# Performance work log

Measured on AMD Instinct MI355X. Metric: run time of the kernel, lower is better.

Reference implementation:

```python
import jax, jax.numpy as jnp
from jax import lax

D_MODEL = 2048
BATCH = 2
SEQ = 4096
DEPTH = 2
DEC_BATCH = 8
DEC_SEQ = 8
PAST_LEN = 16384
PAGE_SIZE = 128

D_A = D_MODEL // 2
DH_A = 128
H_A = D_A // DH_A
D_B = D_MODEL - D_A
DH_B = 64
H_B = D_B // DH_B
LORA_W = 96
LORA_A = 96
LORA_G = 256
B_COLS = 3 * D_B + LORA_W + LORA_A + LORA_G
SPLIT_B = [D_B, 2 * D_B, 3 * D_B, 3 * D_B + LORA_W, 3 * D_B + LORA_W + LORA_A]
IN_COLS = 3 * D_A + B_COLS
POOL_WINDOWS = (2, 4, 8, 16)
N_POOL_GROUPS = len(POOL_WINDOWS)
G_POOL = D_MODEL // N_POOL_GROUPS
POOL_BUF = max(POOL_WINDOWS) - 1
D_FF = 4 * D_MODEL
N_AB = (DEPTH + 1) // 2
N_C = DEPTH // 2
Q_BLOCK = 128
EPS_RMS = 1e-6
EPS_LNX = 64e-5


def rms_norm(x, g):
    xf = x.astype(jnp.float32)
    y = xf * lax.rsqrt(jnp.mean(xf * xf, axis=-1, keepdims=True) + EPS_RMS)
    return (y * g.astype(jnp.float32)).astype(x.dtype)


def adaln(c, w_ada, b_ada):
    mod = jax.nn.silu(c) @ w_ada + b_ada
    return jnp.split(mod[:, None, :], 6, axis=-1)


def modulate(x, g, shift, scale):
    return rms_norm(x, g) * (1 + scale) + shift


def stick_breaking(q, q_pos, k, v, k_pos, bias):
    z = (jnp.einsum('bqhd,bkhd->bhqk', q, k).astype(jnp.float32) * (DH_A ** -0.5)
         + bias.astype(jnp.float32)[None, :, None, None])
    mask = k_pos[None, :] < q_pos[:, None]
    neg = jnp.where(mask, jax.nn.log_sigmoid(-z), 0.0)
    after = lax.cumsum(neg, axis=3, reverse=True) - neg
    w = jnp.where(mask, jnp.exp(jax.nn.log_sigmoid(z) + after), 0.0)
    return jnp.einsum('bhqk,bkhd->bqhd', w.astype(v.dtype), v)


def stick_breaking_prompt(q, k, v, bias):
    Bt, S = q.shape[:2]
    nb = S // Q_BLOCK
    pos = jnp.arange(S, dtype=jnp.int32)
    qb = q.reshape(Bt, nb, Q_BLOCK, H_A, DH_A).transpose(1, 0, 2, 3, 4)
    qpos = pos.reshape(nb, Q_BLOCK)
    out = lax.map(lambda blk: stick_breaking(blk[0], blk[1], k, v, pos, bias), (qb, qpos))
    return out.transpose(1, 0, 2, 3, 4).reshape(Bt, S, H_A, DH_A)


def make_attend(past, bias):
    if past is None:
        return lambda q, k, v: stick_breaking_prompt(q, k, v, bias)
    k_past, v_past = past

    def attend(q, k, v):
        n_past, T = k_past.shape[1], q.shape[1]
        kf = jnp.concatenate([k_past, k], axis=1)
        vf = jnp.concatenate([v_past, v], axis=1)
        q_pos = n_past + jnp.arange(T, dtype=jnp.int32)
        k_pos = jnp.arange(n_past + T, dtype=jnp.int32)
        return stick_breaking(q, q_pos, kf, vf, k_pos, bias)
    return attend


def rwkv7_scan(r, decay, k, v, kk, a, s0):
    def step(S, inp):
        r_t, w_t, k_t, v_t, kk_t, a_t = inp
        sa = jnp.einsum('bhvk,bhk->bhv', S, -kk_t)
        S = (S * w_t[:, :, None, :] + sa[..., None] * (kk_t * a_t)[:, :, None, :]
             + v_t[..., None] * k_t[:, :, None, :])
        return S, jnp.einsum('bhvk,bhk->bhv', S, r_t)
    xs = tuple(jnp.swapaxes(t, 0, 1) for t in (r, decay, k, v, kk, a))
    S, y = lax.scan(step, s0, xs)
    return jnp.swapaxes(y, 0, 1), S


def rwkv7_branch(pb, pb_prev, s0, W, i):
    Bt, T, _ = pb.shape
    f32 = jnp.float32
    heads = lambda t: t.reshape(Bt, T, H_B, DH_B)
    z = pb + W['mu_shift'][i] * (jnp.concatenate([pb_prev, pb[:, :-1]], axis=1) - pb)
    zr, zk, zv, zw, za, zg = jnp.split(z, SPLIT_B, axis=-1)
    w_log = -jax.nn.softplus(-(W['w0'][i] + jnp.tanh(zw) @ W['w_up'][i])) - 0.5
    decay = jnp.exp(-jnp.exp(w_log.astype(f32)))
    a = jax.nn.sigmoid(W['a0'][i] + za @ W['a_up'][i])
    g = jax.nn.sigmoid(zg) @ W['g_up'][i]
    kk = heads((zk * W['k_k'][i]).astype(f32))
    kk = kk * lax.rsqrt(jnp.sum(kk * kk, axis=-1, keepdims=True) + 1e-12)
    k = zk * (1 + (a - 1) * W['k_a'][i])
    r4, k4, v4, a4 = [heads(t.astype(f32)) for t in (zr, k, zv, a)]
    y, s_new = rwkv7_scan(r4, heads(decay), k4, v4, kk, a4, s0.astype(f32))
    mean = jnp.mean(y, axis=-1, keepdims=True)
    var = jnp.mean(jnp.square(y - mean), axis=-1, keepdims=True)
    y = ((y - mean) * lax.rsqrt(var + EPS_LNX)).reshape(Bt, T, D_B) * W['lnx_g'][i] + W['lnx_b'][i]
    bonus = jnp.sum(r4 * k4 * W['r_k'][i], axis=-1, keepdims=True) * v4
    y = y + bonus.reshape(Bt, T, D_B)
    return (y * g).astype(pb.dtype), s_new


def ab_mixer(h, attend, shift_prev, s0, W, i):
    Bt, T, _ = h.shape
    p = h @ W['w_in'][i]
    q = p[..., :D_A].reshape(Bt, T, H_A, DH_A)
    k = p[..., D_A:2 * D_A].reshape(Bt, T, H_A, DH_A)
    v = p[..., 2 * D_A:3 * D_A].reshape(Bt, T, H_A, DH_A)
    o_a = attend(q, k, v).reshape(Bt, T, D_A)
    pb = p[..., 3 * D_A:]
    o_b, s_new = rwkv7_branch(pb, shift_prev[:, None, :], s0, W, i)
    out = jnp.concatenate([o_a, o_b.astype(o_a.dtype)], axis=-1) @ W['w_out'][i]
    return out, k, v, pb[:, -1], s_new


def pool_mixer(ext, n_prev, pos0, w_pool, pool_scale):
    Bt, L, _ = ext.shape
    T = L - n_prev
    xf = ext.astype(jnp.float32)
    csum = jnp.concatenate([jnp.zeros_like(xf[:, :1]), jnp.cumsum(xf, axis=1)], axis=1)
    t_ext = jnp.arange(n_prev, L, dtype=jnp.int32)
    pos = pos0 + jnp.arange(T, dtype=jnp.int32)
    cur = xf[:, n_prev:]
    groups = []
    for gi, wlen in enumerate(POOL_WINDOWS):
        sl = slice(gi * G_POOL, (gi + 1) * G_POOL)
        lo = jnp.maximum(t_ext + 1 - wlen, 0)
        win = csum[:, t_ext + 1, sl] - csum[:, lo, sl]
        cnt = jnp.minimum(wlen, pos + 1).astype(jnp.float32)
        groups.append(win / cnt[None, :, None] - cur[..., sl])
    m = jnp.stack(groups, axis=2)
    y = jnp.einsum('btgc,gcd->btgd', m, w_pool.astype(jnp.float32)).reshape(Bt, T, D_MODEL)
    return (y * pool_scale).astype(ext.dtype)


def mlp(h, w1, w2):
    return jnp.square(jax.nn.relu(h @ w1)) @ w2


def trunk(x, c, pos0, past_kv, shift0, wkv0, pool0, W):
    ks, vs, wkvs, shifts, pools = [], [], [], [], []
    for l in range(DEPTH):
        mod = adaln(c, W['w_ada'][l], W['b_ada'][l])
        g = W['norm_g'][l]
        h = modulate(x, g[0], mod[0], mod[1])
        if l % 2 == 0:
            i = l // 2
            attend = make_attend(None if past_kv is None else past_kv[i], W['sb_bias'][i])
            out, k_new, v_new, sh, s_new = ab_mixer(h, attend, shift0[i], wkv0[i], W, i)
            ks.append(k_new)
            vs.append(v_new)
            shifts.append(sh)
            wkvs.append(s_new)
        else:
            j = l // 2
            ext = jnp.concatenate([pool0[j].astype(h.dtype), h], axis=1)
            out = pool_mixer(ext, pool0[j].shape[1], pos0, W['w_pool'][j], W['pool_scale'][j])
            pools.append(ext[:, -POOL_BUF:])
        x = x + mod[2] * rms_norm(out, g[1])
        h = modulate(x, g[2], mod[3], mod[4])
        x = x + mod[5] * rms_norm(mlp(h, W['w_mlp1'][l], W['w_mlp2'][l]), g[3])
    return (x, jnp.stack(ks, axis=1), jnp.stack(vs, axis=1), jnp.stack(wkvs, axis=0),
            jnp.stack(shifts, axis=0), jnp.stack(pools, axis=0))


def setup_inputs(seed: int = 0) -> dict:
    key = jax.random.key(seed)
    keys = iter(jax.random.split(key, 48))
    f32 = jnp.float32
    nrm = lambda shape, s: jax.random.normal(next(keys), shape, f32) * s
    n_pages = PAST_LEN // PAGE_SIZE
    n_used = DEC_BATCH * n_pages
    n_pool = n_used + (n_used + 3) // 4
    perm = jax.random.permutation(next(keys), n_pool)
    page_table = perm[:n_used].reshape(DEC_BATCH, n_pages).astype(jnp.int32)
    return {
        'x_prompt': nrm((BATCH, SEQ, D_MODEL), 1.0),
        'x_sample': nrm((DEC_BATCH, DEC_SEQ, D_MODEL), 1.0),
        'cache_k': nrm((n_pool, N_AB, PAGE_SIZE, H_A, DH_A), 1.0),
        'cache_v': nrm((n_pool, N_AB, PAGE_SIZE, H_A, DH_A), 1.0),
        'page_table': page_table,
        'state_wkv': nrm((N_AB, DEC_BATCH, H_B, DH_B, DH_B), 1.0),
        'state_shift': nrm((N_AB, DEC_BATCH, B_COLS), 1.0),
        'state_pool': nrm((N_C, DEC_BATCH, POOL_BUF, D_MODEL), 1.0),
        'c_prompt': nrm((BATCH, D_MODEL), 1.0),
        'c_sample': nrm((DEC_BATCH, D_MODEL), 1.0),
        'w_ada': nrm((DEPTH, D_MODEL, 6 * D_MODEL), 0.5 * D_MODEL ** -0.5),
        'b_ada': nrm((DEPTH, 6 * D_MODEL), 0.01),
        'norm_g': 1.0 + nrm((DEPTH, 4, D_MODEL), 0.05),
        'w_in': nrm((N_AB, D_MODEL, IN_COLS), D_MODEL ** -0.5),
        'w_out': nrm((N_AB, D_MODEL, D_MODEL), D_MODEL ** -0.5),
        'sb_bias': -6.0 + nrm((N_AB, H_A), 0.5),
        'mu_shift': jax.random.uniform(next(keys), (N_AB, B_COLS), f32),
        'w0': -1.0 + nrm((N_AB, D_B), 0.5),
        'w_up': nrm((N_AB, LORA_W, D_B), 0.1 * LORA_W ** -0.5),
        'a0': nrm((N_AB, D_B), 0.1),
        'a_up': nrm((N_AB, LORA_A, D_B), 0.1 * LORA_A ** -0.5),
        'g_up': nrm((N_AB, LORA_G, D_B), LORA_G ** -0.5),
        'k_k': 0.85 + nrm((N_AB, D_B), 0.05),
        'k_a': 1.0 + nrm((N_AB, D_B), 0.05),
        'r_k': nrm((N_AB, H_B, DH_B), 0.1),
        'lnx_g': 1.0 + nrm((N_AB, D_B), 0.05),
        'lnx_b': nrm((N_AB, D_B), 0.01),
        'w_pool': nrm((N_C, N_POOL_GROUPS, G_POOL, G_POOL), G_POOL ** -0.5),
        'pool_scale': 1.0 + nrm((N_C, D_MODEL), 0.1),
        'w_mlp1': nrm((DEPTH, D_MODEL, D_FF), D_MODEL ** -0.5),
        'w_mlp2': nrm((DEPTH, D_FF, D_MODEL), D_FF ** -0.5),
    }


def reference(x_prompt, x_sample, cache_k, cache_v, page_table, state_wkv, state_shift, state_pool,
              c_prompt, c_sample, w_ada, b_ada, norm_g, w_in, w_out, sb_bias, mu_shift, w0, w_up, a0,
              a_up, g_up, k_k, k_a, r_k, lnx_g, lnx_b, w_pool, pool_scale, w_mlp1, w_mlp2):
    W = {'w_ada': w_ada, 'b_ada': b_ada, 'norm_g': norm_g, 'w_in': w_in, 'w_out': w_out,
         'sb_bias': sb_bias, 'mu_shift': mu_shift, 'w0': w0, 'w_up': w_up, 'a0': a0, 'a_up': a_up,
         'g_up': g_up, 'k_k': k_k, 'k_a': k_a, 'r_k': r_k, 'lnx_g': lnx_g, 'lnx_b': lnx_b,
         'w_pool': w_pool, 'pool_scale': pool_scale, 'w_mlp1': w_mlp1, 'w_mlp2': w_mlp2}
    bp, bs = x_prompt.shape[0], x_sample.shape[0]
    shift0 = jnp.zeros((N_AB, bp, B_COLS), x_prompt.dtype)
    wkv0 = jnp.zeros((N_AB, bp, H_B, DH_B, DH_B), jnp.float32)
    pool0 = jnp.zeros((N_C, bp, 0, D_MODEL), x_prompt.dtype)
    y_prompt, k_p, v_p, wkv_p, sh_p, pool_p = trunk(x_prompt, c_prompt, 0, None, shift0, wkv0, pool0, W)
    past_len = page_table.shape[1] * PAGE_SIZE
    past_kv = [(cache_k[page_table, i].reshape(bs, past_len, H_A, DH_A),
                cache_v[page_table, i].reshape(bs, past_len, H_A, DH_A)) for i in range(N_AB)]
    y_sample, k_s, v_s, wkv_s, sh_s, pool_s = trunk(x_sample, c_sample, past_len, past_kv,
                                                    state_shift, state_wkv, state_pool, W)
    return (y_prompt, y_sample, k_p, v_p, k_s, v_s, wkv_p, wkv_s, sh_p, sh_s, pool_p, pool_s)
```

## Files before the change

### kernel.hip

```cpp
#include <hip/hip_runtime.h>
#include <cstdio>
#include <cstdint>
namespace pg8 {
#define PG8_LAS __attribute__((address_space(3)))
typedef unsigned short bf16_t;
typedef short bf16x8 __attribute__((ext_vector_type(8)));
typedef float f32x4 __attribute__((ext_vector_type(4)));
typedef unsigned u32x4 __attribute__((ext_vector_type(4)));
constexpr int BM = 256, BK = 64, HALF = 128, HTB = HALF * BK * 2  , STAGE_BYTES = 8 * HTB, NXCD = 8, WGM = 8;

__host__ __device__ __forceinline__ int lds_byte(int r, int c) { const int st = (r >> 4) * 2 + (c >> 5), rr = r & 15, cc = c & 31, ob = rr * 64 + cc * 2; return st * 1024 + (ob ^ (((ob >> 9) & 1) << 5)); }
__host__ __device__ __forceinline__ void stage_rc(int b, int& R, int& C) { const int st = b / 1024, sb = b % 1024, swz = sb ^ (((sb >> 9) & 1) << 5); R = (st >> 1) * 16 + swz / 64; C = (st & 1) * 32 + (swz % 64) / 2; }
__host__ __device__ __forceinline__ int perm32(int rho) { const int n = rho >> 4, i = rho & 15; return 8 * (i >> 2) + 4 * n + (i & 3); }

struct Unit { int pm, pn, kc; };
struct Gemm { const bf16_t* A; const bf16_t* Bt; int M, N, K, lda, ldb; };

struct StaticOrder {
    int nM, nN, nwg, G, c;
    __host__ __device__ void init(int M, int N, int G_, int c_) { nM = M / BM; nN = N / BM; nwg = nM * nN; G = G_; c = c_; }
    __host__ __device__ bool next(int i, Unit& u) const {
        const long L = (long)i * G + c; if (L >= nwg) return false;
        int wgid = (int)L; { const int q = nwg / NXCD, r = nwg % NXCD, xcd = wgid % NXCD, off = wgid / NXCD; wgid = (xcd < r ? xcd * (q + 1) : r * (q + 1) + (xcd - r) * q) + off; }
        const int nig = WGM * nN, gid = wgid / nig, fm = gid * WGM, gsz = (nM - fm) < WGM ? (nM - fm) : WGM;
// ... 396 lines not shown
    __device__ __forceinline__ float* outp() const { return ((float* const __attribute__((address_space(4)))*)__builtin_amdgcn_kernarg_segment_ptr())[N_IN]; }
    __device__ __forceinline__ unsigned char* wsp() const { return ((unsigned char* const __attribute__((address_space(4)))*)__builtin_amdgcn_kernarg_segment_ptr())[N_IN + 1]; }
};
template <int CTRL> __device__ __forceinline__ float dpp_f(float x) { return __builtin_bit_cast(float, __builtin_amdgcn_mov_dpp(__builtin_bit_cast(int, x), CTRL, 0xf, 0xf, true)); }
#define readlane_f(x, l) __builtin_bit_cast(float, __builtin_amdgcn_readlane(__builtin_bit_cast(int, (float)(x)), (l)))
__device__ __forceinline__ float wave_sum(float v) {
    v += dpp_f<0xB1>(v); v += dpp_f<0x4E>(v); v += dpp_f<0x141>(v); v += dpp_f<0x140>(v);
    auto s = __builtin_amdgcn_permlane16_swap(__float_as_uint(v), __float_as_uint(v), false, false);
    v = __uint_as_float(s[0]) + __uint_as_float(s[1]);
    auto t = __builtin_amdgcn_permlane32_swap(__float_as_uint(v), __float_as_uint(v), false, false);
    return __uint_as_float(t[0]) + __uint_as_float(t[1]);
}
__device__ __forceinline__ float sigmoidf_(float x) { return 1.f / (1.f + __expf(-x)); }
__device__ __forceinline__ float softplusf_(float x) { return fmaxf(x, 0.f) + log1pf(__expf(-fabsf(x))); }
__device__ __forceinline__ int mod_row(int r) { return r < NPR ? (r >> 12) : 2 + ((r - NPR) >> 3); }
#define WSP(T, off) ((T*)(F.wsp() + (off)))

struct CvtItem { const float* W; bf16* WT; int ldw, ldt, k0, n0; };
__device__ __forceinline__ void item_load(float (&tv)[32], const CvtItem& d, int lane) {
#pragma unroll
    for (int i = 0; i < 32; ++i) tv[i] = __builtin_nontemporal_load(d.W + (size_t)(d.k0 + 2 * i + (lane >> 5)) * d.ldw + d.n0 + (lane & 31));
}
__device__ __forceinline__ void item_store(const float (&tv)[32], const CvtItem& d, LAS float* scr, int lane) {
#pragma unroll
    for (int i = 0; i < 32; ++i) scr[(2 * i + (lane >> 5)) * 33 + (lane & 31)] = tv[i];
    LDS_WAIT(); asm volatile("" ::: "memory");
    const int c = lane & 7;
#pragma unroll
    for (int j = 0; j < 4; ++j) { const int n = (lane >> 3) + 8 * j; const LAS float* s = scr + (8 * c) * 33 + n;
        u32x4 o; o.x = cvt_pk_bf16(s[0 * 33], s[1 * 33]); o.y = cvt_pk_bf16(s[2 * 33], s[3 * 33]); o.z = cvt_pk_bf16(s[4 * 33], s[5 * 33]); o.w = cvt_pk_bf16(s[6 * 33], s[7 * 33]);
        *(GAS u32x4*)(d.WT + (size_t)(d.n0 + n) * d.ldt + d.k0 + 8 * c) = o; }
    LDS_WAIT(); asm volatile("" ::: "memory");
}
constexpr int IT_IN = 32 * 206, IT_OUT = 32 * 64, IT_W1 = 32 * 256, IT_W2 = 128 * 64, IT_PL = 8 * 16, NIT_ALL = IT_IN + IT_OUT + 2 * IT_W1 + 2 * IT_W2 + 4 * IT_PL;
__device__ __forceinline__ CvtItem item_decode(Ctx& F, int it) {
    int r = it; CvtItem d; int N;
    if (r < IT_IN) { d.W = F.in(I_WIN); d.WT = WSP(bf16, WS_WIN); N = INCOLS; d.ldt = DM; }
    else if ((r -= IT_IN) < IT_OUT) { d.W = F.in(I_WOUT); d.WT = WSP(bf16, WS_WOUT); N = DM; d.ldt = DM; }
    else if ((r -= IT_OUT) < 2 * IT_W1) { const int l = r / IT_W1; r -= l * IT_W1; d.W = F.in(I_W1) + (size_t)l * DM * DFF; d.WT = WSP(bf16, WS_W1) + (size_t)l * DFF * DM; N = DFF; d.ldt = DM; }
    else if ((r -= 2 * IT_W1) < 2 * IT_W2) { const int l = r / IT_W2; r -= l * IT_W2; d.W = F.in(I_W2) + (size_t)l * DFF * DM; d.WT = WSP(bf16, WS_W2) + (size_t)l * DM * DFF; N = DM; d.ldt = DFF; }
    else { r -= 2 * IT_W2; const int g = r / IT_PL; r -= g * IT_PL; d.W = F.in(I_WPOOL) + (size_t)g * 512 * 512; d.WT = WSP(bf16, WS_WPOOL) + (size_t)(g * 512) * DM + g * 512; N = 512; d.ldt = DM; }
    const int nblk = N / 32, kb = r / nblk, nb = r - kb * nblk;
    d.ldw = N; d.k0 = 64 * kb; d.n0 = 32 * nb; return d;
}
__device__ __forceinline__ void convert_run(Ctx& F, int first, int stride, int lim, LAS float* scr) {
    int it = first; if (it >= lim) return;
    float ta[32], tb[32]; CvtItem da = item_decode(F, it), db = da; item_load(ta, da, F.lane);
    for (;;) {
        const int i2 = it + stride; const bool h2 = i2 < lim; if (h2) { db = item_decode(F, i2); item_load(tb, db, F.lane); }
        item_store(ta, da, scr, F.lane); if (!h2) break;
        const int i3 = i2 + stride; const bool h3 = i3 < lim; if (h3) { da = item_decode(F, i3); item_load(ta, da, F.lane); }
        item_store(tb, db, scr, F.lane); if (!h3) break;
        it = i3; }
}
constexpr int NCVT = 40, N_HIDE = 24000;
__device__ __forceinline__ void phase_prologue(Ctx& F) {
    LAS float* scr = (LAS float*)(F.lds + F.wave * 16384);
    const int gw = F.vcu * NWAVES + F.wave, NGW = F.G * NWAVES;
    convert_run(F, gw, NGW, IT_IN, scr);
    if (F.G > NCVT + 8) convert_run(F, IT_IN + N_HIDE + gw, NGW, NIT_ALL, scr); else convert_run(F, IT_IN + gw, NGW, NIT_ALL, scr);
    for (int i = F.vcu * NTHR + F.tid; i < 3072 * 64; i += F.G * NTHR) {
        const int kc = i / 3072, n = i - kc * 3072, reg = n >> 10, nn = n & 1023;
        float v[8];
        if (reg == 0) {
#pragma unroll
            for (int j = 0; j < 8; ++j) { const int k = 8 * kc + j; v[j] = (k < 96) ? F.in(I_WUP)[(size_t)k * 1024 + nn] : 0.f; } }
        else if (reg == 1) {
#pragma unroll
            for (int j = 0; j < 8; ++j) { const int k = 8 * kc + j - 96; v[j] = (k >= 0 && k < 96) ? F.in(I_AUP)[(size_t)k * 1024 + nn] : 0.f; } }
        else {
#pragma unroll
            for (int j = 0; j < 8; ++j) { const int k = 8 * kc + j - 192; v[j] = (k >= 0 && k < 256) ? F.in(I_GUP)[(size_t)k * 1024 + nn] : 0.f; } }
        u32x4 o; o.x = cvt_pk_bf16(v[0], v[1]); o.y = cvt_pk_bf16(v[2], v[3]); o.z = cvt_pk_bf16(v[4], v[5]); o.w = cvt_pk_bf16(v[6], v[7]);
        *(GAS u32x4*)(WSP(bf16, WS_LWT) + (size_t)n * 512 + 8 * kc) = o;
    }
    __syncthreads();
    LAS float* sc = (LAS float*)F.lds;
    LAS float* part = (LAS float*)(F.lds + 81920);
    for (int i = F.tid; i < NMR * DM; i += NTHR) { const int r = i >> 11, k = i & 2047; const float c = r < 2 ? F.in(I_CP)[r * DM + k] : F.in(I_CS)[(r - 2) * DM + k]; sc[i] = c / (1.f + __expf(-c)); }
    __syncthreads();
    float* MOD = WSP(float, WS_MOD);
    float* MODP = WSP(float, WS_G);
    for (int u = F.vcu; u < 512; u += F.G) {
        const bool whole = u < 256; const int task = whole ? u : 256 + ((u - 256) >> 1), kh = whole ? 0 : (u - 256) & 1, klen = whole ? 256 : 128;
        const int l = task / 192, cb = (task - l * 192) * 64;
        const float* W = F.in(I_WADA) + (size_t)l * DM * 12288 + cb + F.lane;
        float acc[NMR];
#pragma unroll
        for (int r = 0; r < NMR; ++r) acc[r] = 0.f;
        const int kbeg = kh * 1024 + F.wave * klen;
        for (int k = kbeg; k < kbeg + klen; k += 16) {
            float wv[16];
#pragma unroll
            for (int j = 0; j < 16; ++j) wv[j] = __builtin_nontemporal_load(W + (size_t)(k + j) * 12288);
#pragma unroll
            for (int j = 0; j < 16; j += 4)
#pragma unroll
                for (int r = 0; r < NMR; ++r) { const f32x4 s = *(const LAS f32x4*)(sc + r * DM + k + j); acc[r] += (s.x * wv[j] + s.y * wv[j + 1]) + (s.z * wv[j + 2] + s.w * wv[j + 3]); }
        }
#pragma unroll
        for (int r = 0; r < NMR; ++r) part[(F.wave * NMR + r) * 64 + F.lane] = acc[r];
        __syncthreads();
        for (int i = F.tid; i < NMR * 64; i += NTHR) { const int r = i >> 6, c = i & 63; float s = 0.f;
#pragma unroll
            for (int w = 0; w < NWAVES; ++w) s += part[(w * NMR + r) * 64 + c];
            if (kh == 0) s += F.in(I_BADA)[l * 12288 + cb + c];
            if (whole) MOD[(size_t)(l * NMR + r) * 12288 + cb + c] = s; else MODP[((size_t)kh * NMR + r) * 8192 + (cb - 4096) + c] = s; }
        __syncthreads();
    }
}

struct Row { f32x4 v[8]; };
__device__ __forceinline__ void row_load(Row& R, const float* p, int lane) {
#pragma unroll
    for (int j = 0; j < 8; ++j) R.v[j] = *(const GAS f32x4*)(p + j * 256 + lane * 4);
}
__device__ __forceinline__ void row_load_bf16(Row& R, const bf16* p, int lane) {
#pragma unroll
    for (int j = 0; j < 8; ++j) { const u32x2 w = *(const GAS u32x2*)(p + j * 256 + lane * 4);
        R.v[j] = (f32x4){__uint_as_float(w.x << 16), __uint_as_float(w.x & 0xffff0000u), __uint_as_float(w.y << 16), __uint_as_float(w.y & 0xffff0000u)}; }
}
__device__ __forceinline__ float row_sumsq(const Row& R) { float s = 0.f;
#pragma unroll
    for (int j = 0; j < 8; ++j) s += (R.v[j].x * R.v[j].x + R.v[j].y * R.v[j].y) + (R.v[j].z * R.v[j].z + R.v[j].w * R.v[j].w);
    return wave_sum(s); }
__device__ __forceinline__ const float* x_in_row(Ctx& F, int r) { return r < NPR ? F.in(I_XP) + (size_t)r * DM : F.in(I_XS) + (size_t)(r - NPR) * DM; }
__device__ __forceinline__ void row_modulate(Row& H, const Row& X, float rstd, const float* g, const float* shift, const float* scale, int lane) {
#pragma unroll
    for (int j = 0; j < 8; ++j) { const int c = j * 256 + lane * 4; const f32x4 gg = *(const GAS f32x4*)(g + c), sh = *(const GAS f32x4*)(shift + c), sc = *(const GAS f32x4*)(scale + c);
        H.v[j] = X.v[j] * rstd * gg * (sc + 1.f) + sh; }
}
__device__ __forceinline__ void row_store_bf16(const Row& H, bf16* p, int lane) {
#pragma unroll
    for (int j = 0; j < 8; ++j) { u32x2 w; w.x = cvt_pk_bf16(H.v[j].x, H.v[j].y); w.y = cvt_pk_bf16(H.v[j].z, H.v[j].w); *(GAS u32x2*)(p + j * 256 + lane * 4) = w; }
}
__device__ __forceinline__ void row_store_f32(const Row& H, float* p, int lane) {
#pragma unroll
    for (int j = 0; j < 8; ++j) *(GAS f32x4*)(p + j * 256 + lane * 4) = H.v[j];
}
__device__ __forceinline__ void row_store_f32_nt(const Row& H, float* p, int lane) {
#pragma unroll
    for (int j = 0; j < 8; ++j) __builtin_nontemporal_store(H.v[j], (GAS f32x4*)(p + j * 256 + lane * 4));
}
struct RowB { u32x2 w[8]; };
__device__ __forceinline__ void rowb_load(RowB& R, const bf16* p, int lane) {
#pragma unroll
    for (int j = 0; j < 8; ++j) R.w[j] = *(const GAS u32x2*)(p + j * 256 + lane * 4);
}
__device__ __forceinline__ void rowb_cvt(Row& R, const RowB& B) {
#pragma unroll
    for (int j = 0; j < 8; ++j) R.v[j] = (f32x4){__uint_as_float(B.w[j].x << 16), __uint_as_float(B.w[j].x & 0xffff0000u), __uint_as_float(B.w[j].y << 16), __uint_as_float(B.w[j].y & 0xffff0000u)};
}
constexpr int PSET_FLOATS = 3 * DM;
static_assert(NSM == 64 && 3 * PSET_FLOATS * 4 <= RING_BYTES, "row phases: 8 workgroups x 8 waves take the sample rows; three parameter sets in LDS");
template <int KIND, int L> __device__ __forceinline__ void stage_row_params(Ctx& F) {
    const float* MOD = WSP(float, WS_MOD); const float* ng = F.in(I_NG) + (size_t)L * 4 * DM;
    const int nset = F.vcu < 8 ? 3 : 2;
#define RP_LD4(p) (*(const GAS f32x4*)(p))
    for (int i = F.tid; i < nset * (DM / 4); i += NTHR) {
        const int s = i >> 9, c = (i & 511) * 4, mr = s < 2 ? s : 2 + F.vcu;
        const float* m = MOD + (size_t)(L * NMR + mr) * 12288;
        f32x4 v0 = {0.f, 0.f, 0.f, 0.f}, v1 = v0, v2 = v0;
        if (KIND == 0) { v1 = RP_LD4(ng + c) * (RP_LD4(m + DM + c) + 1.f); v2 = RP_LD4(m + c); }
        else if (KIND == 1) { v0 = RP_LD4(m + 2 * DM + c) * RP_LD4(ng + DM + c); v1 = RP_LD4(ng + 2 * DM + c) * (RP_LD4(m + 4 * DM + c) + 1.f); v2 = RP_LD4(m + 3 * DM + c); }
        else { v0 = RP_LD4(m + 5 * DM + c) * RP_LD4(ng + 3 * DM + c);
               if (KIND == 2) { const float* m1 = MOD + (size_t)(1 * NMR + mr) * 12288; v1 = RP_LD4(F.in(I_NG) + (size_t)4 * DM + c) * (RP_LD4(m1 + DM + c) + 1.f); v2 = RP_LD4(m1 + c); } }
        LAS float* d = (LAS float*)F.lds + s * PSET_FLOATS + c;
        *(LAS f32x4*)d = v0; *(LAS f32x4*)(d + DM) = v1; *(LAS f32x4*)(d + 2 * DM) = v2;
    }
#undef RP_LD4
    __syncthreads();
}
__device__ __forceinline__ const LAS float* row_pset(Ctx& F, int r) { return (const LAS float*)F.lds + (r < NPR ? (r >> 12) : 2) * PSET_FLOATS; }
__device__ __forceinline__ void row_residual_l(Row& X, const Row& O, const LAS float* ps, int lane) {
    const float rstd = rsqrtf(row_sumsq(O) * (1.f / DM) + EPS_RMS);
#pragma unroll
    for (int j = 0; j < 8; ++j) { const f32x4 gt = *(const LAS f32x4*)(ps + j * 256 + lane * 4); X.v[j] = X.v[j] + gt * (O.v[j] * rstd); }
}
__device__ __forceinline__ void row_modulate_l(Row& H, const Row& X, const LAS float* ps, int lane) {
    const float rstd = rsqrtf(row_sumsq(X) * (1.f / DM) + EPS_RMS);
#pragma unroll
    for (int j = 0; j < 8; ++j) { const int c = j * 256 + lane * 4; const f32x4 a = *(const LAS f32x4*)(ps + DM + c), sh = *(const LAS f32x4*)(ps + 2 * DM + c); H.v[j] = X.v[j] * rstd * a + sh; }
}
__device__ __forceinline__ void phase_mod0(Ctx& F) {
    stage_row_params<0, 0>(F);
    const int gw = F.vcu * NWAVES + F.wave, NGW = F.G * NWAVES, samp = F.vcu < 8 ? NPR + F.vcu * 8 + F.wave : NTOK; bf16* Hb = WSP(bf16, WS_H);
    Row Xn; row_load(Xn, x_in_row(F, gw), F.lane);
    for (int r = gw; r < NPR; r += NGW) {
        Row X = Xn, H; const int rn = r + NGW, rp = rn < NPR ? rn : (samp < NTOK ? samp : r);
        row_load(Xn, x_in_row(F, rp), F.lane);
        row_modulate_l(H, X, row_pset(F, r), F.lane);
        row_store_bf16(H, Hb + (size_t)r * DM, F.lane);
    }
    if (samp < NTOK) { Row H; row_modulate_l(H, Xn, row_pset(F, samp), F.lane); row_store_bf16(H, Hb + (size_t)samp * DM, F.lane); }
}
__device__ __forceinline__ void row_residual(Row& X, const Row& O, const float* ga, const float* gate, int lane) {
    const float rstd = rsqrtf(row_sumsq(O) * (1.f / DM) + EPS_RMS);
#pragma unroll
    for (int j = 0; j < 8; ++j) { const int c = j * 256 + lane * 4; const f32x4 gg = *(const GAS f32x4*)(ga + c), gt = *(const GAS f32x4*)(gate + c); X.v[j] = X.v[j] + gt * (O.v[j] * rstd * gg); }
}
template <int NK> __device__ __forceinline__ void row_load_out(Ctx& F, Row& O, int r, int lane) {
    if (r < NPR) { const bf16* op = WSP(bf16, WS_OUT) + (size_t)r * DM;
#pragma unroll
        for (int j = 0; j < 8; ++j) { const u32x2 w = *(const GAS u32x2*)(op + j * 256 + lane * 4);
            O.v[j] = (f32x4){__uint_as_float(w.x << 16), __uint_as_float(w.x & 0xffff0000u), __uint_as_float(w.y << 16), __uint_as_float(w.y & 0xffff0000u)}; }
        return; }
    const float* pp = WSP(float, WS_PART) + (size_t)(r - NPR) * DM;
    row_load(O, pp, lane);
    for (int kc = 1; kc < NK; ++kc) { Row T; row_load(T, pp + (size_t)kc * 64 * DM, lane);
#pragma unroll
        for (int j = 0; j < 8; ++j) O.v[j] += T.v[j]; }
}
__device__ __forceinline__ f32x4 ld_bf4(const bf16* p) { const u32x2 w = *(const GAS u32x2*)p; return (f32x4){__uint_as_float(w.x << 16), __uint_as_float(w.x & 0xffff0000u), __uint_as_float(w.y << 16), __uint_as_float(w.y & 0xffff0000u)}; }
__device__ __forceinline__ void row_load_pool(Ctx& F, Row& O, int r, int lane) {
    if (r < NPR) { const int t = r & (SEQ - 1); const bf16* op = WSP(bf16, WS_OUT) + (size_t)r * DM + lane * 4;
#pragma unroll
        for (int j8 = 0; j8 < 8; ++j8) { constexpr int dummy = 0; (void)dummy; const int wlen = 2 << (j8 >> 1), n = (t + 1) < wlen ? (t + 1) : wlen;
            const f32x4 cur = ld_bf4(op + j8 * 256); f32x4 sum = cur;
            for (int j = 1; j < n; ++j) sum += ld_bf4(op + j8 * 256 - (size_t)j * DM);
            O.v[j8] = sum * (1.f / (float)n) - cur; }
    } else { const int rs = r - NPR, b = rs >> 3, t = rs & 7; const float* pp = WSP(float, WS_PART) + lane * 4;
#pragma unroll
        for (int j8 = 0; j8 < 8; ++j8) { const int wlen = 2 << (j8 >> 1); f32x4 cur = {0.f, 0.f, 0.f, 0.f}, sum = {0.f, 0.f, 0.f, 0.f};
            for (int j = 0; j < wlen; ++j) { const int tj = t - j, pr = tj >= 0 ? rs - j : 64 + b * PBUF + PBUF + tj;
                const f32x4 g = *(const GAS f32x4*)(pp + (size_t)pr * DM + j8 * 256) + *(const GAS f32x4*)(pp + (size_t)(256 + pr) * DM + j8 * 256);
                sum += g; if (j == 0) cur = g; }
            O.v[j8] = sum * (1.f / (float)wlen) - cur; }
    }
}
template <int L> __device__ __forceinline__ void phase_postmix(Ctx& F) {
    stage_row_params<1, L>(F);
    const int gw = F.vcu * NWAVES + F.wave, NGW = F.G * NWAVES, samp = F.vcu < 8 ? NPR + F.vcu * 8 + F.wave : NTOK;
    bf16* Hb = WSP(bf16, WS_H); bf16* XR = WSP(bf16, WS_XR); const bf16* OUTb = WSP(bf16, WS_OUT);
    Row Xf; RowB Xb, Ob;
    if (L == 0) { row_load(Xf, x_in_row(F, gw), F.lane); rowb_load(Ob, OUTb + (size_t)gw * DM, F.lane); } else rowb_load(Xb, XR + (size_t)gw * DM, F.lane);
    for (int r = gw; r < NPR; r += NGW) {
        Row X, O, H; const int rn = r + NGW, rp = rn < NPR ? rn : (samp < NTOK ? samp : r), ro = rn < NPR ? rn : r;
        if (L == 0) { X = Xf; rowb_cvt(O, Ob); row_load(Xf, x_in_row(F, rp), F.lane); rowb_load(Ob, OUTb + (size_t)ro * DM, F.lane); }
        else { rowb_cvt(X, Xb); rowb_load(Xb, XR + (size_t)rp * DM, F.lane); row_load_pool(F, O, r, F.lane); }
        const LAS float* ps = row_pset(F, r);
        row_residual_l(X, O, ps, F.lane);
        row_store_bf16(X, XR + (size_t)r * DM, F.lane);
        row_modulate_l(H, X, ps, F.lane);
        row_store_bf16(H, Hb + (size_t)r * DM, F.lane);
    }
    if (samp < NTOK) { Row X, O, H; if (L == 0) { X = Xf; row_load_out<8>(F, O, samp, F.lane); } else { rowb_cvt(X, Xb); row_load_pool(F, O, samp, F.lane); }
        const LAS float* ps = row_pset(F, samp);
        row_residual_l(X, O, ps, F.lane);
        row_store_bf16(X, XR + (size_t)samp * DM, F.lane);
        row_modulate_l(H, X, ps, F.lane);
        row_store_bf16(H, Hb + (size_t)samp * DM, F.lane); }
}
template <int L> __device__ __forceinline__ void phase_postmlp(Ctx& F) {
    stage_row_params<L == 0 ? 2 : 3, L>(F);
    const int gw = F.vcu * NWAVES + F.wave, NGW = F.G * NWAVES, samp = F.vcu < 8 ? NPR + F.vcu * 8 + F.wave : NTOK;
    bf16* XR = WSP(bf16, WS_XR); const bf16* OUTb = WSP(bf16, WS_OUT);
    RowB Xb, Ob; rowb_load(Xb, XR + (size_t)gw * DM, F.lane); rowb_load(Ob, OUTb + (size_t)gw * DM, F.lane);
    for (int r = gw; r < NPR; r += NGW) {
        Row X, O; const int rn = r + NGW, rp = rn < NPR ? rn : (samp < NTOK ? samp : r), ro = rn < NPR ? rn : r;
        rowb_cvt(X, Xb); rowb_cvt(O, Ob); rowb_load(Xb, XR + (size_t)rp * DM, F.lane); rowb_load(Ob, OUTb + (size_t)ro * DM, F.lane);
        const LAS float* ps = row_pset(F, r);
        row_residual_l(X, O, ps, F.lane);
        if (L == 0) {
            row_store_bf16(X, XR + (size_t)r * DM, F.lane);
            Row H; row_modulate_l(H, X, ps, F.lane);
            row_store_bf16(H, WSP(bf16, WS_H) + (size_t)r * DM, F.lane);
            const int t = r & (SEQ - 1); if (t >= SEQ - PBUF) row_store_f32(H, F.outp() + O_PLP + ((size_t)(r >> 12) * PBUF + (t - (SEQ - PBUF))) * DM, F.lane);
        } else row_store_f32_nt(X, F.outp() + O_YP + (size_t)r * DM, F.lane);
    }
    if (samp < NTOK) { Row X, O; rowb_cvt(X, Xb); row_load_out<32>(F, O, samp, F.lane);
        const LAS float* ps = row_pset(F, samp); const int rs = samp - NPR;
        row_residual_l(X, O, ps, F.lane);
        if (L == 0) {
            row_store_bf16(X, XR + (size_t)samp * DM, F.lane);
            Row H; row_modulate_l(H, X, ps, F.lane);
            row_store_bf16(H, WSP(bf16, WS_H) + (size_t)samp * DM, F.lane);
            row_store_f32(H, F.outp() + O_PLS + ((size_t)(rs >> 3) * PBUF + 7 + (rs & 7)) * DM, F.lane);
        } else row_store_f32_nt(X, F.outp() + O_YS + (size_t)rs * DM, F.lane); }
    if (L == 0) {
        const float* SP = F.in(I_SPOOL); bf16* Hb = WSP(bf16, WS_H);
        for (int i = F.vcu * NTHR + F.tid; i < DBAT * PBUF * 512; i += F.G * NTHR) { const int c4 = (i & 511) * 4, bi = i >> 9, b = bi / PBUF, k = bi - b * PBUF;
            const f32x4 v = *(const GAS f32x4*)(SP + (size_t)bi * DM + c4); u32x2 w; w.x = cvt_pk_bf16(v.x, v.y); w.y = cvt_pk_bf16(v.z, v.w);
            *(GAS u32x2*)(Hb + (size_t)(NTOK + bi) * DM + c4) = w;
            if (k >= 8) *(GAS f32x4*)(F.outp() + O_PLS + ((size_t)b * PBUF + (k - 8)) * DM + c4) = v; }
    }
}

__device__ __forceinline__ void phase_kv_prep(Ctx& F) {
    { const float* MODP = WSP(float, WS_G); float* MOD = WSP(float, WS_MOD);
      for (int i = F.vcu * NTHR + F.tid; i < NMR * 8192; i += F.G * NTHR) { const int r = i >> 13, c = i & 8191; MOD[(size_t)(1 * NMR + r) * 12288 + 4096 + c] = MODP[(size_t)r * 8192 + c] + MODP[((size_t)NMR + r) * 8192 + c]; } }
    const float* P = WSP(float, WS_P);
    for (int i = F.vcu * NTHR + F.tid; i < (NBATCH + DBAT) * BCOLS; i += F.G * NTHR) {
        const int b = i / BCOLS, c = i - b * BCOLS; const int r = b < NBATCH ? b * SEQ + SEQ - 1 : NPR + (b - NBATCH) * DSEQ + DSEQ - 1;
        F.outp()[(b < NBATCH ? O_SHP + (size_t)b * BCOLS : O_SHS + (size_t)(b - NBATCH) * BCOLS) + c] = (b < NBATCH && c < 3072) ? ldbf(WSP(bf16, WS_PBH) + (size_t)r * 3072 + c) : P[(size_t)r * PBLD + c];
    }
    { const int gw = F.vcu * NWAVES + F.wave, NGW = F.G * NWAVES; const float* mu = F.in(I_MU); bf16* LA = WSP(bf16, WS_LA);
      for (int r = gw; r < NTOK; r += NGW) {
        const float* pb = P + (size_t)r * PBLD; const float* prev; bool hp;
        if (r < NPR) { const int t = r & (SEQ - 1); hp = t > 0; prev = pb - PBLD; }
        else { const int rs = r - NPR, b = rs >> 3, t = rs & 7; hp = true; prev = t > 0 ? pb - PBLD : F.in(I_SSH) + (size_t)b * BCOLS; }
        float v[8];
        { const int c0 = 3072 + F.lane * 8; const bool act = F.lane < 56; const f32x4 z4 = {0.f, 0.f, 0.f, 0.f};
          f32x4 pa = z4, pc = z4, qa = z4, qc = z4, ma = z4, mc = z4;
          if (act) { pa = *(const GAS f32x4*)(pb + c0); pc = *(const GAS f32x4*)(pb + c0 + 4); ma = *(const GAS f32x4*)(mu + c0); mc = *(const GAS f32x4*)(mu + c0 + 4);
                     if (hp) { qa = *(const GAS f32x4*)(prev + c0); qc = *(const GAS f32x4*)(prev + c0 + 4); } }
          const f32x4 za = pa + ma * (qa - pa), zc = pc + mc * (qc - pc);
          const float kz = F.lane < 12 ? 2.f : 1.f;
#pragma unroll
          for (int j = 0; j < 8; ++j) { const float z = j < 4 ? za[j & 3] : zc[j & 3]; const float sg = 1.f / (1.f + __expf(-kz * z));
              v[j] = !act ? 0.f : (F.lane < 12 ? 2.f * sg - 1.f : (F.lane < 24 ? z : sg)); } }
        u32x4 o; o.x = cvt_pk_bf16(v[0], v[1]); o.y = cvt_pk_bf16(v[2], v[3]); o.z = cvt_pk_bf16(v[4], v[5]); o.w = cvt_pk_bf16(v[6], v[7]);
        *(GAS u32x4*)(LA + (size_t)r * 512 + F.lane * 8) = o;
      } }
}
__device__ __forceinline__ void phase_rwkv_prep(Ctx& F) {
    const float* P = WSP(float, WS_P); const float* LWO = WSP(float, WS_LWO);
    const int gw = F.vcu * NWAVES + F.wave, NGW = F.G * NWAVES;
    float* RWV = WSP(float, WS_RWV); float* SCL = WSP(float, WS_SCL);
    const float* mu = F.in(I_MU);
    for (int u = gw; u < NSM * 4; u += NGW) {
        const int r = NPR + (u >> 2), hq = u & 3;
        const float* pb = P + (size_t)r * PBLD; const float* prev; const bool hp = true;
        { const int rs = r - NPR, b = rs >> 3, t = rs & 7; prev = t > 0 ? pb - PBLD : F.in(I_SSH) + (size_t)b * BCOLS; }
        const float* lw = LWO + (size_t)r * 3072;
        float pr[4], pk[4], pv[4], qr_[4], qk[4], qv[4], lwl[4], lal[4], lgl[4];
#pragma unroll
        for (int i = 0; i < 4; ++i) { const int col = (hq * 4 + i) * 64 + F.lane;
            pr[i] = pb[col]; pk[i] = pb[1024 + col]; pv[i] = pb[2048 + col];
            qr_[i] = hp ? prev[col] : 0.f; qk[i] = hp ? prev[1024 + col] : 0.f; qv[i] = hp ? prev[2048 + col] : 0.f;
            lwl[i] = lw[col]; lal[i] = lw[1024 + col]; lgl[i] = lw[2048 + col]; }
#pragma unroll
        for (int i = 0; i < 4; ++i) { const int h = hq * 4 + i, col = h * 64 + F.lane;
            const float zr = pr[i] + mu[col] * (qr_[i] - pr[i]), zk = pk[i] + mu[1024 + col] * (qk[i] - pk[i]), zv = pv[i] + mu[2048 + col] * (qv[i] - pv[i]);
            const float wl = F.in(I_W0)[col] + lwl[i], al = F.in(I_A0)[col] + lal[i], gl = lgl[i];
            const float wlog = -softplusf_(-wl) - 0.5f, decay = __expf(-__expf(wlog));
            const float a = sigmoidf_(al);
            const float kkr = zk * F.in(I_KK)[col], kk = kkr * rsqrtf(wave_sum(kkr * kkr) + 1e-12f);
            const float k = zk * (1.f + (a - 1.f) * F.in(I_KA)[col]);
            const float bb = kk * a;
            const float bonus = wave_sum(zr * k * F.in(I_RK)[col]), beta = wave_sum(bb * zr), kappa = wave_sum(k * zr);
            float* base = RWV + ((size_t)r * HB + h) * 512;
            base[F.lane] = decay; base[64 + F.lane] = kk; base[128 + F.lane] = bb; base[192 + F.lane] = k; base[256 + F.lane] = zr; base[320 + F.lane] = zv; base[384 + F.lane] = decay * zr;
            if (F.lane == 0) { float* s_ = SCL + ((size_t)r * HB + h) * 4; s_[0] = beta; s_[1] = kappa; s_[2] = bonus; s_[3] = 0.f; }
        }
    }
}

namespace sba {
typedef short bf16x8 __attribute__((ext_vector_type(8)));
typedef short s16x4 __attribute__((ext_vector_type(4)));
typedef float f32x16 __attribute__((ext_vector_type(16)));
constexpr int SHM = 16384, LDQ = 1024;
#define SB_KSWZ(row, colB) ((row) * 256 + ((colB) ^ (((row) & 7) << 4)))
#define SB_SBAR() __builtin_amdgcn_sched_barrier(0)
__device__ __forceinline__ int v_st(int k, int c) { const int kk = (k & ~0xC) | ((k & 4) << 1) | ((k & 8) >> 1); return ((kk >> 3) * 4 + (c >> 5)) * 512 + ((kk & 7) * 32 + (c & 31)) * 2; }
__device__ __forceinline__ int v_rd_base(int lane) { return ((lane & 3) << 3) | (((lane >> 2) & 3) << 6) | (((lane >> 4) & 1) << 5) | (((lane >> 5) & 1) << 8); }
__device__ __forceinline__ int crow(int r, int hi) { return (r & 3) + 8 * (r >> 2) + 4 * hi; }
__device__ __forceinline__ void qkt(f32x16& p0, f32x16& p1, const char* Kt, int r32, int hi, const bf16x8* qr) {
    p0 = f32x16{}; p1 = f32x16{};
    const char* kb[4];
#pragma unroll
    for (int dd = 0; dd < 4; ++dd) kb[dd] = Kt + SB_KSWZ(r32, (dd * 16 + hi * 8) * 2);
#pragma unroll
    for (int d0 = 0; d0 < 8; ++d0) { const char* a = kb[d0 & 3] + (d0 >> 2) * 128;
        const bf16x8 b0 = *reinterpret_cast<const bf16x8*>(a);
        const bf16x8 b1 = *reinterpret_cast<const bf16x8*>(a + 32 * 256);
        p0 = __builtin_amdgcn_mfma_f32_32x32x16_bf16(b0, qr[d0], p0, 0, 0, 0);
        p1 = __builtin_amdgcn_mfma_f32_32x32x16_bf16(b1, qr[d0], p1, 0, 0, 0); }
}
__device__ __forceinline__ void pv_tile(f32x16* o, int vb0, bf16x8 pa0, bf16x8 pa1, bf16x8 pa2, bf16x8 pa3) {
#define SB_TRRD(dst, off) asm volatile("ds_read_b64_tr_b16 %0, %1 offset:%2" : "=&v"(dst) : "v"(vb0), "i"(off) : "memory")
#define SB_PV_D0(d0) do { s16x4 l0, l1, l2, l3, h0, h1, h2, h3; constexpr int b_ = (d0) * 512; \
        SB_TRRD(l0, b_); SB_TRRD(h0, b_ + 2048); SB_TRRD(l1, b_ + 4096); SB_TRRD(h1, b_ + 6144); SB_TRRD(l2, b_ + 8192); SB_TRRD(h2, b_ + 10240); SB_TRRD(l3, b_ + 12288); SB_TRRD(h3, b_ + 14336); \
        asm volatile("s_waitcnt lgkmcnt(0)" ::: "memory"); SB_SBAR(); \
        o[d0] = __builtin_amdgcn_mfma_f32_32x32x16_bf16(pa0, (bf16x8){l0[0], l0[1], l0[2], l0[3], h0[0], h0[1], h0[2], h0[3]}, o[d0], 0, 0, 0); \
        o[d0] = __builtin_amdgcn_mfma_f32_32x32x16_bf16(pa1, (bf16x8){l1[0], l1[1], l1[2], l1[3], h1[0], h1[1], h1[2], h1[3]}, o[d0], 0, 0, 0); \
        o[d0] = __builtin_amdgcn_mfma_f32_32x32x16_bf16(pa2, (bf16x8){l2[0], l2[1], l2[2], l2[3], h2[0], h2[1], h2[2], h2[3]}, o[d0], 0, 0, 0); \
        o[d0] = __builtin_amdgcn_mfma_f32_32x32x16_bf16(pa3, (bf16x8){l3[0], l3[1], l3[2], l3[3], h3[0], h3[1], h3[2], h3[3]}, o[d0], 0, 0, 0); } while (0)
    SB_PV_D0(0); SB_PV_D0(1); SB_PV_D0(2); SB_PV_D0(3);
#undef SB_PV_D0
#undef SB_TRRD
}
__device__ __forceinline__ float swap_other(float x, int hi) {
    auto rr = __builtin_amdgcn_permlane32_swap(__float_as_uint(x), __float_as_uint(x), false, false);
    return __uint_as_float(hi ? rr[0] : rr[1]);
}
template <bool MASK> __device__ __forceinline__ void sb_weights(f32x16& p0, f32x16& p1, float& carry, float C2, float b2, int dq, int hi) {
    float T[8];
#pragma unroll
    for (int g = 0; g < 8; ++g) {
        float iv[4], be[4];
#pragma unroll
        for (int k = 0; k < 4; ++k) { const int r = (g & 3) * 4 + k; const float s = g < 4 ? p0[r] : p1[r];
            const float z2 = fminf(fmaf(s, C2, b2), 64.f), e = __builtin_amdgcn_exp2f(z2), i_ = __builtin_amdgcn_rcpf(1.f + e); float b_ = e * i_, ii = i_;
            if (MASK) { const int c = (r & 3) + 8 * (r >> 2) + (g < 4 ? 0 : 32); const bool vis = c < dq; ii = vis ? ii : 1.f; b_ = vis ? b_ : 0.f; }
            iv[k] = ii; be[k] = b_; }
        const float ex2 = iv[3], ex1 = iv[2] * iv[3], ex0 = iv[1] * ex1; T[g] = iv[0] * ex0;
        const float w0 = be[0] * ex0, w1 = be[1] * ex1, w2 = be[2] * ex2, w3 = be[3];
        if (g < 4) { p0[(g & 3) * 4 + 0] = w0; p0[(g & 3) * 4 + 1] = w1; p0[(g & 3) * 4 + 2] = w2; p0[(g & 3) * 4 + 3] = w3; }
        else { p1[(g & 3) * 4 + 0] = w0; p1[(g & 3) * 4 + 1] = w1; p1[(g & 3) * 4 + 2] = w2; p1[(g & 3) * 4 + 3] = w3; }
    }
    float suf = carry;
#pragma unroll
    for (int g = 7; g >= 0; --g) {
        const float To = swap_other(T[g], hi);
        const float E = hi ? suf : suf * To;
#pragma unroll
        for (int k = 0; k < 4; ++k) { if (g < 4) p0[(g & 3) * 4 + k] *= E; else p1[(g & 3) * 4 + k] *= E; }
        suf = suf * (T[g] * To);
    }
    carry = suf;
}
__device__ __forceinline__ void pack_p(const f32x16& p0, const f32x16& p1, bf16x8& pa0, bf16x8& pa1, bf16x8& pa2, bf16x8& pa3) {
#define SB_PK4(P, B_, OUT) do { unsigned a0 = cvt_pk_bf16(P[B_ + 0], P[B_ + 1]), a1 = cvt_pk_bf16(P[B_ + 2], P[B_ + 3]); \
        unsigned b0 = cvt_pk_bf16(P[B_ + 4], P[B_ + 5]), b1 = cvt_pk_bf16(P[B_ + 6], P[B_ + 7]); \
        auto r0 = __builtin_amdgcn_permlane32_swap(a0, b0, false, false); auto r1 = __builtin_amdgcn_permlane32_swap(a1, b1, false, false); \
        u32x4 w = {r0[0], r1[0], r0[1], r1[1]}; OUT = *reinterpret_cast<bf16x8*>(&w); } while (0)
    SB_PK4(p0, 0, pa0); SB_PK4(p0, 8, pa1); SB_PK4(p1, 0, pa2); SB_PK4(p1, 8, pa3);
#undef SB_PK4
}
__device__ __forceinline__ void attn_half(Ctx& F, int bh, int x, int half) {
    const int tid = F.tid, wid = F.wave, lane = F.lane, r32 = lane & 31, hi = lane >> 5, b = bh >> 3, h = bh & 7;
    const bf16* Qg = WSP(bf16, WS_QB) + (size_t)(b * SEQ + 256 * x) * LDQ + h * 128;
// ... 824 lines not shown
```

Baseline: 2.169 ms.

## Spread sample-row split-K reduction across 64 workgroups with wave-parallel LDS gather

The 64 sample rows were handled by 8 workgroups with one wave per row, and each wave serially summed all split-K partials (8 or 32) in row_load_out. Now each of 64 workgroups owns one sample row: all 8 waves each load and sum a slice of the partials, write them into LDS, and wave 0 adds the slices and finishes the residual/modulate work. Parameter staging is extended so every one of these workgroups holds its sample's modulation set. The cost is an extra __syncthreads and more LDS, and the reduction now also runs in workgroups that otherwise only handle prompt rows.

```diff
diff --git a/kernel.hip b/kernel.hip
--- a/kernel.hip
+++ b/kernel.hip
@@ -572,13 +572,13 @@
     for (int j = 0; j < 8; ++j) R.v[j] = (f32x4){__uint_as_float(B.w[j].x << 16), __uint_as_float(B.w[j].x & 0xffff0000u), __uint_as_float(B.w[j].y << 16), __uint_as_float(B.w[j].y & 0xffff0000u)};
 }
 constexpr int PSET_FLOATS = 3 * DM;
-static_assert(NSM == 64 && 3 * PSET_FLOATS * 4 <= RING_BYTES, "row phases: 8 workgroups x 8 waves take the sample rows; three parameter sets in LDS");
+static_assert(NSM == 64 && 3 * PSET_FLOATS * 4 + 7 * DM * 4 <= RING_BYTES, "row phases: 8 workgroups x 8 waves take the sample rows; three parameter sets in LDS");
 template <int KIND, int L> __device__ __forceinline__ void stage_row_params(Ctx& F) {
     const float* MOD = WSP(float, WS_MOD); const float* ng = F.in(I_NG) + (size_t)L * 4 * DM;
-    const int nset = F.vcu < 8 ? 3 : 2;
+    const int nset = F.vcu < 64 ? 3 : 2;
 #define RP_LD4(p) (*(const GAS f32x4*)(p))
     for (int i = F.tid; i < nset * (DM / 4); i += NTHR) {
-        const int s = i >> 9, c = (i & 511) * 4, mr = s < 2 ? s : 2 + F.vcu;
+        const int s = i >> 9, c = (i & 511) * 4, mr = s < 2 ? s : 2 + (F.vcu >> 3);
         const float* m = MOD + (size_t)(L * NMR + mr) * 12288;
         f32x4 v0 = {0.f, 0.f, 0.f, 0.f}, v1 = v0, v2 = v0;
         if (KIND == 0) { v1 = RP_LD4(ng + c) * (RP_LD4(m + DM + c) + 1.f); v2 = RP_LD4(m + c); }
@@ -604,7 +604,7 @@
 }
 __device__ __forceinline__ void phase_mod0(Ctx& F) {
     stage_row_params<0, 0>(F);
-    const int gw = F.vcu * NWAVES + F.wave, NGW = F.G * NWAVES, samp = F.vcu < 8 ? NPR + F.vcu * 8 + F.wave : NTOK; bf16* Hb = WSP(bf16, WS_H);
+    const int gw = F.vcu * NWAVES + F.wave, NGW = F.G * NWAVES, samp = (F.vcu < 64 && F.wave == 0) ? NPR + F.vcu : NTOK; bf16* Hb = WSP(bf16, WS_H);
     Row Xn; row_load(Xn, x_in_row(F, gw), F.lane);
     for (int r = gw; r < NPR; r += NGW) {
         Row X = Xn, H; const int rn = r + NGW, rp = rn < NPR ? rn : (samp < NTOK ? samp : r);
@@ -648,9 +648,29 @@
             O.v[j8] = sum * (1.f / (float)wlen) - cur; }
     }
 }
+template <int NK> __device__ __forceinline__ void sample_row_gather(Ctx& F, Row& O, int s) {
+    constexpr int PER = NK / 8; const float* pp = WSP(float, WS_PART) + ((size_t)(F.wave * PER) * 64 + s) * DM; Row T[PER];
+#pragma unroll
+    for (int k = 0; k < PER; ++k) row_load(T[k], pp + (size_t)k * 64 * DM, F.lane);
+    O = T[0];
+#pragma unroll
+    for (int k = 1; k < PER; ++k)
+#pragma unroll
+        for (int j = 0; j < 8; ++j) O.v[j] += T[k].v[j];
+    LAS float* sl = (LAS float*)F.lds + 3 * PSET_FLOATS;
+    if (F.wave > 0) {
+#pragma unroll
+        for (int j = 0; j < 8; ++j) *(LAS f32x4*)(sl + (F.wave - 1) * DM + j * 256 + F.lane * 4) = O.v[j]; }
+    __syncthreads();
+    if (F.wave == 0) {
+#pragma unroll
+        for (int w = 0; w < 7; ++w)
+#pragma unroll
+            for (int j = 0; j < 8; ++j) O.v[j] += *(const LAS f32x4*)(sl + w * DM + j * 256 + F.lane * 4); }
+}
 template <int L> __device__ __forceinline__ void phase_postmix(Ctx& F) {
     stage_row_params<1, L>(F);
-    const int gw = F.vcu * NWAVES + F.wave, NGW = F.G * NWAVES, samp = F.vcu < 8 ? NPR + F.vcu * 8 + F.wave : NTOK;
+    const int gw = F.vcu * NWAVES + F.wave, NGW = F.G * NWAVES, samp = (F.vcu < 64 && F.wave == 0) ? NPR + F.vcu : NTOK;
     bf16* Hb = WSP(bf16, WS_H); bf16* XR = WSP(bf16, WS_XR); const bf16* OUTb = WSP(bf16, WS_OUT);
     Row Xf; RowB Xb, Ob;
     if (L == 0) { row_load(Xf, x_in_row(F, gw), F.lane); rowb_load(Ob, OUTb + (size_t)gw * DM, F.lane); } else rowb_load(Xb, XR + (size_t)gw * DM, F.lane);
@@ -664,7 +684,8 @@
         row_modulate_l(H, X, ps, F.lane);
         row_store_bf16(H, Hb + (size_t)r * DM, F.lane);
     }
-    if (samp < NTOK) { Row X, O, H; if (L == 0) { X = Xf; row_load_out<8>(F, O, samp, F.lane); } else { rowb_cvt(X, Xb); row_load_pool(F, O, samp, F.lane); }
+    Row Og; if (L == 0 && F.vcu < 64) sample_row_gather<8>(F, Og, F.vcu);
+    if (samp < NTOK) { Row X, O, H; if (L == 0) { X = Xf; O = Og; } else { rowb_cvt(X, Xb); row_load_pool(F, O, samp, F.lane); }
         const LAS float* ps = row_pset(F, samp);
         row_residual_l(X, O, ps, F.lane);
         row_store_bf16(X, XR + (size_t)samp * DM, F.lane);
@@ -673,7 +694,7 @@
 }
 template <int L> __device__ __forceinline__ void phase_postmlp(Ctx& F) {
     stage_row_params<L == 0 ? 2 : 3, L>(F);
-    const int gw = F.vcu * NWAVES + F.wave, NGW = F.G * NWAVES, samp = F.vcu < 8 ? NPR + F.vcu * 8 + F.wave : NTOK;
+    const int gw = F.vcu * NWAVES + F.wave, NGW = F.G * NWAVES, samp = (F.vcu < 64 && F.wave == 0) ? NPR + F.vcu : NTOK;
     bf16* XR = WSP(bf16, WS_XR); const bf16* OUTb = WSP(bf16, WS_OUT);
     RowB Xb, Ob; rowb_load(Xb, XR + (size_t)gw * DM, F.lane); rowb_load(Ob, OUTb + (size_t)gw * DM, F.lane);
     for (int r = gw; r < NPR; r += NGW) {
@@ -688,7 +709,8 @@
             const int t = r & (SEQ - 1); if (t >= SEQ - PBUF) row_store_f32(H, F.outp() + O_PLP + ((size_t)(r >> 12) * PBUF + (t - (SEQ - PBUF))) * DM, F.lane);
         } else row_store_f32_nt(X, F.outp() + O_YP + (size_t)r * DM, F.lane);
     }
-    if (samp < NTOK) { Row X, O; rowb_cvt(X, Xb); row_load_out<32>(F, O, samp, F.lane);
+    Row Og; if (F.vcu < 64) sample_row_gather<32>(F, Og, F.vcu);
+    if (samp < NTOK) { Row X, O = Og; rowb_cvt(X, Xb);
         const LAS float* ps = row_pset(F, samp); const int rs = samp - NPR;
         row_residual_l(X, O, ps, F.lane);
         if (L == 0) {
```

Measured after the change: 2.105 ms. 1.03x faster.
